# Kernel tuning notes

Hardware: AMD Instinct MI355X
Metric: run time of the kernel (lower is better)

## Reference

```python
import math
import jax, jax.numpy as jnp
from jax import lax

D_MODEL = 2048
BATCH = 2
SEQ = 16384
DEPTH = 1

CHUNK = 64
N_PREV_CHUNKS = 8
BAND = (N_PREV_CHUNKS + 1) * CHUNK
ATTN_HEADS = 8
ATTN_HEAD_DIM = 128
ATTN_WIDTH = ATTN_HEADS * ATTN_HEAD_DIM
REL_CLIP = 128
SSM_WIDTH = D_MODEL // 2
SSM_GROUP = 16
SSM_GROUPS = SSM_WIDTH // SSM_GROUP
SSM_STATE = 64
DT_MIN = 0.001
DT_MAX = 0.1
IN_SPLITS = (ATTN_WIDTH, 2 * ATTN_WIDTH, 3 * ATTN_WIDTH, 3 * ATTN_WIDTH + SSM_WIDTH,
             3 * ATTN_WIDTH + SSM_WIDTH + D_MODEL)
IN_WIDTH = 3 * ATTN_WIDTH + SSM_WIDTH + 2 * D_MODEL
PEER_HEADS = 8
PEER_NKEYS = 128
PEER_EXPERTS = PEER_NKEYS * PEER_NKEYS
PEER_HALF = 128
PEER_QDIM = 2 * PEER_HALF
PEER_TOPK = 16
PEER_BLOCK = 128
PLE_DIM = 256
LN_EPS = 1e-5


def layer_norm(x, g, b):
    xf = x.astype(jnp.float32)
    mu = jnp.mean(xf, axis=-1, keepdims=True)
    var = jnp.mean(jnp.square(xf - mu), axis=-1, keepdims=True)
    y = (xf - mu) * lax.rsqrt(var + LN_EPS)
    return (y * g + b).astype(x.dtype)


def rms_norm(x, g):
    xf = x.astype(jnp.float32)
    y = xf * lax.rsqrt(jnp.mean(jnp.square(xf), axis=-1, keepdims=True) + LN_EPS)
    return (y * g).astype(x.dtype)


def chunk_attention(q, k, v, rel_bias):
    b, s, h, dh = q.shape
    nc = s // CHUNK
    pad = N_PREV_CHUNKS * CHUNK
    kp = jnp.pad(k, ((0, 0), (pad, 0), (0, 0), (0, 0)))
    vp = jnp.pad(v, ((0, 0), (pad, 0), (0, 0), (0, 0)))
    q_pos = jnp.arange(CHUNK)
    k_pos = jnp.arange(BAND)
    rel = (pad + q_pos)[:, None] - k_pos[None, :]
    rel_idx = jnp.clip(rel, -REL_CLIP, REL_CLIP) + REL_CLIP
    bias = rel_bias[:, rel_idx].astype(jnp.float32)
    scale = dh ** -0.5
    qc = q.reshape(b, nc, CHUNK, h, dh).transpose(1, 0, 2, 3, 4)

    def one_chunk(args):
        c, qb = args
        start = c * CHUNK
        kb = lax.dynamic_slice_in_dim(kp, start, BAND, axis=1)
        vb = lax.dynamic_slice_in_dim(vp, start, BAND, axis=1)
        sc = jnp.einsum('bqhd,bkhd->bhqk', qb, kb).astype(jnp.float32) * scale + bias
        valid = (start - pad + k_pos) >= 0
        sc = jnp.where(valid, sc, -1e30)
        w = jax.nn.softmax(sc, axis=-1).astype(vb.dtype)
        return jnp.einsum('bhqk,bkhd->bqhd', w, vb)

    out = lax.map(one_chunk, (jnp.arange(nc), qc))
    return out.transpose(1, 0, 2, 3, 4).reshape(b, s, h * dh)


def _complex_affine_combine(e1, e2):
    a1r, a1i, b1r, b1i = e1
    a2r, a2i, b2r, b2i = e2
    ar = a1r * a2r - a1i * a2i
    ai = a1r * a2i + a1i * a2r
    br = a2r * b1r - a2i * b1i + b2r
    bi = a2r * b1i + a2i * b1r + b2i
    return (ar, ai, br, bi)


def s5_scan(u, lam_re, lam_im, log_dt, b_re, b_im, c_re, c_im, d_skip):
    s = u.shape[1]
    lr = lam_re.astype(jnp.float32)
    li = lam_im.astype(jnp.float32)
    dt = jnp.exp(log_dt.astype(jnp.float32))[:, None]
    mag = jnp.exp(lr * dt)
    ab_re = mag * jnp.cos(li * dt)
    ab_im = mag * jnp.sin(li * dt)
    nr = ab_re - 1.0
    ni = ab_im
    den = lr * lr + li * li
    f_re = (nr * lr + ni * li) / den
    f_im = (ni * lr - nr * li) / den
    br = b_re.astype(jnp.float32)
    bi = b_im.astype(jnp.float32)
    bb_re = f_re[..., None] * br - f_im[..., None] * bi
    bb_im = f_re[..., None] * bi + f_im[..., None] * br
    uf = u.astype(jnp.float32)
    bu_re = jnp.einsum('bsgh,gph->bsgp', uf, bb_re)
    bu_im = jnp.einsum('bsgh,gph->bsgp', uf, bb_im)
    g, p_dim = ab_re.shape
    a_re = jnp.broadcast_to(ab_re, (1, s, g, p_dim))
    a_im = jnp.broadcast_to(ab_im, (1, s, g, p_dim))
    _, _, h_re, h_im = lax.associative_scan(
        _complex_affine_combine, (a_re, a_im, bu_re, bu_im), axis=1)
    y = (jnp.einsum('ghp,bsgp->bsgh', c_re.astype(jnp.float32), h_re)
         - jnp.einsum('ghp,bsgp->bsgh', c_im.astype(jnp.float32), h_im)
         + d_skip.astype(jnp.float32) * uf)
    return y.astype(u.dtype)


def mixer(h, w_in, rel_bias, lam_re, lam_im, log_dt, b_re, b_im, c_re, c_im, d_skip,
          w_ssm_glu, w_attn_up, w_ssm_up, w_out):
    b, s, _ = h.shape
    z = h @ w_in
    q, k, v, u, g_attn, g_ssm = jnp.split(z, IN_SPLITS, axis=-1)
    hd = (b, s, ATTN_HEADS, ATTN_HEAD_DIM)
    y_attn = chunk_attention(q.reshape(hd), k.reshape(hd), v.reshape(hd), rel_bias)
    y_ssm = s5_scan(u.reshape(b, s, SSM_GROUPS, SSM_GROUP), lam_re, lam_im, log_dt,
                    b_re, b_im, c_re, c_im, d_skip).reshape(b, s, SSM_WIDTH)
    y_ssm = jax.nn.gelu(y_ssm)
    y_ssm = y_ssm * jax.nn.sigmoid(y_ssm @ w_ssm_glu)
    merged = (jax.nn.sigmoid(g_attn) * (y_attn @ w_attn_up)
              + jax.nn.sigmoid(g_ssm) * (y_ssm @ w_ssm_up))
    return merged @ w_out


def peer_ffn(h, w_q, sub_keys, u_table, v_table):
    b, s, d = h.shape
    q = (h @ w_q).reshape(b, s, PEER_HEADS, 2, PEER_HALF)
    sc = jnp.einsum('bsrch,rckh->bsrck', q, sub_keys).astype(jnp.float32)
    v_half, i_half = lax.top_k(sc, PEER_TOPK)
    cand = v_half[..., 0, :, None] + v_half[..., 1, None, :]
    cand_idx = i_half[..., 0, :, None] * PEER_NKEYS + i_half[..., 1, None, :]
    cand = cand.reshape(b, s, PEER_HEADS, PEER_TOPK * PEER_TOPK)
    cand_idx = cand_idx.reshape(b, s, PEER_HEADS, PEER_TOPK * PEER_TOPK)
    top_sc, pos = lax.top_k(cand, PEER_TOPK)
    experts = jnp.take_along_axis(cand_idx, pos, axis=-1)
    gates = jax.nn.softmax(top_sc, axis=-1)
    nb = s // PEER_BLOCK
    hb = h.reshape(b, nb, PEER_BLOCK, d).transpose(1, 0, 2, 3)
    eb = experts.reshape(b, nb, PEER_BLOCK, PEER_HEADS, PEER_TOPK).transpose(1, 0, 2, 3, 4)
    gb = gates.reshape(b, nb, PEER_BLOCK, PEER_HEADS, PEER_TOPK).transpose(1, 0, 2, 3, 4)

    def apply_block(args):
        hk, ek, gk = args
        u = u_table[ek]
        act = jax.nn.gelu(jnp.einsum('btd,btrkd->btrk', hk, u).astype(jnp.float32))
        w = (gk * act).astype(hk.dtype)
        return jnp.einsum('btrk,btrkd->btd', w, v_table[ek])

    y = lax.map(apply_block, (hb, eb, gb))
    return y.transpose(1, 0, 2, 3).reshape(b, s, d)


def setup_inputs(seed: int = 0) -> dict:
    key = jax.random.key(seed)
    ks = jax.random.split(key, 32)
    f32 = jnp.float32
    beta = (8.0 * DEPTH) ** -0.25
    nrm = lambda k, shape, sc: jax.random.normal(k, shape, f32) * sc
    L = DEPTH
    lam_im0 = jnp.broadcast_to(math.pi * jnp.arange(SSM_STATE, dtype=f32), (L, SSM_GROUPS, SSM_STATE))
    return {
        "x": nrm(ks[0], (BATCH, SEQ, D_MODEL), 1.0),
        "p": nrm(ks[1], (DEPTH, BATCH, SEQ, PLE_DIM), 1.0),
        "ln_in_g": 1.0 + nrm(ks[2], (D_MODEL,), 0.02),
        "ln_in_b": nrm(ks[3], (D_MODEL,), 0.02),
        "w_in": nrm(ks[4], (L, D_MODEL, IN_WIDTH), D_MODEL ** -0.5),
        "attn_rel_bias": nrm(ks[5], (L, ATTN_HEADS, 2 * REL_CLIP + 1), 0.1),
        "ssm_lam_re": -0.5 + nrm(ks[6], (L, SSM_GROUPS, SSM_STATE), 0.01),
        "ssm_lam_im": lam_im0 + nrm(ks[7], (L, SSM_GROUPS, SSM_STATE), 0.01),
        "ssm_log_dt": jax.random.uniform(ks[8], (L, SSM_GROUPS), f32,
                                         math.log(DT_MIN), math.log(DT_MAX)),
        "ssm_b_re": nrm(ks[9], (L, SSM_GROUPS, SSM_STATE, SSM_GROUP), (2 * SSM_GROUP) ** -0.5),
        "ssm_b_im": nrm(ks[10], (L, SSM_GROUPS, SSM_STATE, SSM_GROUP), (2 * SSM_GROUP) ** -0.5),
        "ssm_c_re": nrm(ks[11], (L, SSM_GROUPS, SSM_GROUP, SSM_STATE), SSM_STATE ** -0.5),
        "ssm_c_im": nrm(ks[12], (L, SSM_GROUPS, SSM_GROUP, SSM_STATE), SSM_STATE ** -0.5),
        "ssm_d": nrm(ks[13], (L, SSM_GROUPS, SSM_GROUP), 1.0),
        "w_ssm_glu": nrm(ks[14], (L, SSM_WIDTH, SSM_WIDTH), SSM_WIDTH ** -0.5),
        "w_attn_up": nrm(ks[15], (L, ATTN_WIDTH, D_MODEL), ATTN_WIDTH ** -0.5),
        "w_ssm_up": nrm(ks[16], (L, SSM_WIDTH, D_MODEL), SSM_WIDTH ** -0.5),
        "w_mix_out": nrm(ks[17], (L, D_MODEL, D_MODEL), beta * D_MODEL ** -0.5),
        "ln1_g": 1.0 + nrm(ks[18], (L, D_MODEL), 0.02),
        "ln1_b": nrm(ks[19], (L, D_MODEL), 0.02),
        "w_peer_q": nrm(ks[20], (L, D_MODEL, PEER_HEADS * PEER_QDIM), D_MODEL ** -0.5),
        "peer_sub_keys": nrm(ks[21], (L, PEER_HEADS, 2, PEER_NKEYS, PEER_HALF), PEER_HALF ** -0.5),
        "peer_u": nrm(ks[22], (L, PEER_EXPERTS, D_MODEL), D_MODEL ** -0.5),
        "peer_v": nrm(ks[23], (L, PEER_EXPERTS, D_MODEL), beta * PEER_HEADS ** -0.5),
        "ple_w_in": nrm(ks[24], (L, PLE_DIM, D_MODEL), PLE_DIM ** -0.5),
        "ple_norm_g": 1.0 + nrm(ks[25], (L, D_MODEL), 0.02),
        "ple_w_gate": nrm(ks[26], (L, D_MODEL, D_MODEL), D_MODEL ** -0.5),
        "ln2_g": 1.0 + nrm(ks[27], (L, D_MODEL), 0.02),
        "ln2_b": nrm(ks[28], (L, D_MODEL), 0.02),
    }


def reference(x, p, ln_in_g, ln_in_b, w_in, attn_rel_bias, ssm_lam_re, ssm_lam_im, ssm_log_dt,
              ssm_b_re, ssm_b_im, ssm_c_re, ssm_c_im, ssm_d, w_ssm_glu, w_attn_up, w_ssm_up,
              w_mix_out, ln1_g, ln1_b, w_peer_q, peer_sub_keys, peer_u, peer_v, ple_w_in,
              ple_norm_g, ple_w_gate, ln2_g, ln2_b):
    alpha = (2.0 * DEPTH) ** 0.25
    h = layer_norm(x, ln_in_g, ln_in_b)
    for i in range(DEPTH):
        mix = mixer(h, w_in[i], attn_rel_bias[i], ssm_lam_re[i], ssm_lam_im[i], ssm_log_dt[i],
                    ssm_b_re[i], ssm_b_im[i], ssm_c_re[i], ssm_c_im[i], ssm_d[i],
                    w_ssm_glu[i], w_attn_up[i], w_ssm_up[i], w_mix_out[i])
        h = layer_norm(alpha * h + mix, ln1_g[i], ln1_b[i])
        ple = rms_norm(p[i] @ ple_w_in[i], ple_norm_g[i]) * jax.nn.sigmoid(h @ ple_w_gate[i])
        ffn = peer_ffn(h, w_peer_q[i], peer_sub_keys[i], peer_u[i], peer_v[i])
        h = layer_norm(alpha * h + ffn + ple, ln2_g[i], ln2_b[i])
    return h
```

## Files before the change

### kernel.hip

```cpp
#include <hip/hip_runtime.h>
#include <hip/hip_bf16.h>
#include <hip/hip_cooperative_groups.h>
#include <cstdio>
namespace cg = cooperative_groups;

#ifndef MULTI
#define MULTI 0
#endif

typedef unsigned short u16;
using bf16x8 = __attribute__((ext_vector_type(8))) short;
using f32x4 = __attribute__((ext_vector_type(4))) float;

constexpr int T_ = 32768;
constexpr int S_ = 16384;
constexpr int D_ = 2048;
constexpr int SSM_L = 128;
constexpr int SSM_NC = S_ / SSM_L;
constexpr float ALPHA = 1.189207115002721f;
constexpr size_t MB = 1024ull * 1024ull;

constexpr size_t O_WIN = 0 * MB, O_WGLU = 32 * MB, O_WAU = 34 * MB, O_WSU = 38 * MB, O_WOUT = 42 * MB,
                 O_WPQ = 50 * MB, O_WPG = 58 * MB, O_WPIN = 66 * MB, O_SK = 67 * MB, O_BCAT = 67 * MB + 512 * 1024,
                 O_CCAT = 68 * MB, O_LAM = 68 * MB + 256 * 1024, O_UB = 70 * MB, O_VB = 134 * MB, O_SBUF = 198 * MB,
// ... 787 lines not shown
  int* HI = (int*)(P.ws + O_HI);
  float* Sc = (float*)lds;
  EPI_COORDS
  const int tid = tidx();
  for (int t = bid; t < 256 * 16; t += nb) {
    const int mt = t >> 4, rc = t & 15;
    f32x4 acc[4][4];
    ZERO_ACC(acc)
    gemm_kloop(acc, PQ + (size_t)mt * 128 * D_ + rc * 128, D_, SK + (size_t)rc * 128 * 128, 128, 128, lds);
#pragma unroll
    for (int mi = 0; mi < 4; ++mi) {
      const int m = wm * 64 + mi * 16 + lr;
#pragma unroll
      for (int ni = 0; ni < 4; ++ni) {
        const int n = wn * 64 + ni * 16 + lq * 4;
#pragma unroll
        for (int j = 0; j < 4; ++j) Sc[m * 129 + n + j] = acc[mi][ni][j];
      }
    }
    __syncthreads();
    const int tok = tid & 127, hh = tid >> 7;
    float key[16];
#pragma unroll
    for (int j = 0; j < 16; ++j) key[j] = -INFINITY;
    {
      const float* sp = Sc + tok * 129 + hh * 64;
#pragma unroll 4
      for (int k = 0; k < 64; ++k) {
        const float x = sp[k];
        const float kk = __uint_as_float((__float_as_uint(x) & ~127u) | (unsigned)(127 - (hh * 64 + k)));
#pragma unroll
        for (int j = 15; j >= 1; --j) key[j] = __builtin_amdgcn_fmed3f(key[j - 1], key[j], kk);
        key[0] = fmaxf(key[0], kk);
      }
    }
    __syncthreads();
    float* Lv = (float*)lds;
#pragma unroll
    for (int k = 0; k < 16; ++k) Lv[tid * 17 + k] = key[k];
    __syncthreads();
    if (tid < 128) {
      int ia = 0, ib = 0;
      const float* va = Lv + tid * 17; const float* vb = Lv + (tid + 128) * 17;
      float* ov = HV + ((size_t)(mt * 16 + rc) * 128 + tid) * 16;
      int* oi = HI + ((size_t)(mt * 16 + rc) * 128 + tid) * 16;
      for (int k = 0; k < 16; ++k) {
        const float a = va[ia], b = vb[ib];
        const bool ta = a >= b;
        const unsigned bits = __float_as_uint(ta ? a : b);
        ov[k] = __uint_as_float(bits & ~127u);
        oi[k] = 127 - (int)(bits & 127u);
        ia += ta ? 1 : 0; ib += ta ? 0 : 1;
      }
    }
    __syncthreads();
  }
}

__device__ void phase10(const Params& P, int bid, int nb, u16* lds) {
  int* Lx = (int*)lds + tidx() * 33;
  const float* HV = (const float*)(P.ws + O_HV);
  const int* HI = (const int*)(P.ws + O_HI);
  int* EX = (int*)(P.ws + O_EXP);
  float* GT = (float*)(P.ws + O_GATE);
  for (int i_ = bid * 256 + tidx(); i_ < T_ * 8; i_ += nb * 256) {
    const int r_ = (i_ >> 7) & 7, mt_ = i_ >> 10, tl_ = i_ & 127;
    const int i = (mt_ * 128 + tl_) * 8 + r_;
    const size_t h0 = ((size_t)(mt_ * 16 + r_ * 2) * 128 + tl_) * 16, h1 = h0 + 128 * 16;
    float v0[16], v1[16];
    int i0[16], i1[16];
#pragma unroll
    for (int q = 0; q < 4; ++q) {
      float4 a = *(const float4*)(HV + h0 + q * 4);
      float4 b = *(const float4*)(HV + h1 + q * 4);
      int4 c = *(const int4*)(HI + h0 + q * 4);
      int4 d = *(const int4*)(HI + h1 + q * 4);
      v0[q * 4] = a.x; v0[q * 4 + 1] = a.y; v0[q * 4 + 2] = a.z; v0[q * 4 + 3] = a.w;
      v1[q * 4] = b.x; v1[q * 4 + 1] = b.y; v1[q * 4 + 2] = b.z; v1[q * 4 + 3] = b.w;
      i0[q * 4] = c.x; i0[q * 4 + 1] = c.y; i0[q * 4 + 2] = c.z; i0[q * 4 + 3] = c.w;
      i1[q * 4] = d.x; i1[q * 4 + 1] = d.y; i1[q * 4 + 2] = d.z; i1[q * 4 + 3] = d.w;
    }
    float t[16];
#pragma unroll
    for (int j = 0; j < 16; ++j) t[j] = -INFINITY;
#pragma unroll
    for (int a = 0; a < 16; ++a)
#pragma unroll
      for (int b = 0; b < 16; ++b)
        if ((a + 1) * (b + 1) <= 16) {
          const float sv = v0[a] + v1[b];
#pragma unroll
          for (int j = 15; j >= 1; --j) t[j] = __builtin_amdgcn_fmed3f(t[j - 1], t[j], sv);
          t[0] = fmaxf(t[0], sv);
        }
    const float mx = t[0], thr = t[15];
    float sum = 0.f;
#pragma unroll
    for (int k = 0; k < 16; ++k) sum += __expf(t[k] - mx);
    const float inv = 1.f / sum;
    int cnt = 0;
#pragma unroll
    for (int a = 0; a < 16; ++a)
#pragma unroll
      for (int b = 0; b < 16; ++b)
        if ((a + 1) * (b + 1) <= 16) {
          const float sv = v0[a] + v1[b];
          if (sv >= thr && cnt < 16) {
            Lx[cnt] = i0[a] * 128 + i1[b];
            Lx[16 + cnt] = __float_as_int(__expf(sv - mx) * inv);
            ++cnt;
          }
        }
    asm volatile("s_waitcnt lgkmcnt(0)" ::: "memory");
#pragma unroll
    for (int q = 0; q < 4; ++q) {
      *(int4*)(EX + (size_t)i * 16 + q * 4) = int4{Lx[q * 4], Lx[q * 4 + 1], Lx[q * 4 + 2], Lx[q * 4 + 3]};
      *(float4*)(GT + (size_t)i * 16 + q * 4) =
          float4{__int_as_float(Lx[16 + q * 4]), __int_as_float(Lx[16 + q * 4 + 1]), __int_as_float(Lx[16 + q * 4 + 2]),
                 __int_as_float(Lx[16 + q * 4 + 3])};
    }
    asm volatile("s_waitcnt lgkmcnt(0)" ::: "memory");
  }
}

__device__ __forceinline__ void unpack8(uint4 u, float* f) {
  f[0] = lo2f(u.x); f[1] = hi2f(u.x); f[2] = lo2f(u.y); f[3] = hi2f(u.y);
  f[4] = lo2f(u.z); f[5] = hi2f(u.z); f[6] = lo2f(u.w); f[7] = hi2f(u.w);
}
__device__ __forceinline__ void dec16(uint4 u, float* f) {
  f32x2 a;
  a = __builtin_amdgcn_cvt_pk_f32_fp8((int)u.x, false); f[0] = a.x; f[1] = a.y;
  a = __builtin_amdgcn_cvt_pk_f32_fp8((int)u.x, true);  f[2] = a.x; f[3] = a.y;
  a = __builtin_amdgcn_cvt_pk_f32_fp8((int)u.y, false); f[4] = a.x; f[5] = a.y;
  a = __builtin_amdgcn_cvt_pk_f32_fp8((int)u.y, true);  f[6] = a.x; f[7] = a.y;
  a = __builtin_amdgcn_cvt_pk_f32_fp8((int)u.z, false); f[8] = a.x; f[9] = a.y;
  a = __builtin_amdgcn_cvt_pk_f32_fp8((int)u.z, true);  f[10] = a.x; f[11] = a.y;
  a = __builtin_amdgcn_cvt_pk_f32_fp8((int)u.w, false); f[12] = a.x; f[13] = a.y;
  a = __builtin_amdgcn_cvt_pk_f32_fp8((int)u.w, true);  f[14] = a.x; f[15] = a.y;
}
__device__ __forceinline__ void load_row_bf16(const u16* row, int lane, float* f) {
#pragma unroll
  for (int q = 0; q < 2; ++q) {
    uint4 a = *(const uint4*)(row + q * 1024 + lane * 16);
    uint4 b = *(const uint4*)(row + q * 1024 + lane * 16 + 8);
    unpack8(a, f + q * 16);
    unpack8(b, f + q * 16 + 8);
  }
}
__device__ void phase11(const Params& P, int bid, int nb) {
  const u16* H = (const u16*)(P.ws + O_H);
  const unsigned char* U8 = (const unsigned char*)(P.ws + O_U8);
  const unsigned char* V8 = (const unsigned char*)(P.ws + O_V8);
  const float* RSU = (const float*)(P.ws + O_RSU);
  const float* RSV = (const float*)(P.ws + O_RSV);
  const u16* SG = (const u16*)(P.ws + O_SG);
  const u16* E = (const u16*)(P.ws + O_E);
  const int* EX = (const int*)(P.ws + O_EXP);
  const float* GT = (const float*)(P.ws + O_GATE);
  const int lane = tidx() & 63;
  int sweep = 0;
  for (int tok = bid * 4 + (tidx() >> 6); tok < T_; tok += nb * 4, sweep ^= 1) {
    float hf[32], y[32];
    load_row_bf16(H + (size_t)tok * D_, lane, hf);
#pragma unroll
    for (int k = 0; k < 32; ++k) y[k] = 0.f;
    int ev0 = EX[(size_t)tok * 128 + lane], ev1 = EX[(size_t)tok * 128 + 64 + lane];
    float gv0 = GT[(size_t)tok * 128 + lane], gv1 = GT[(size_t)tok * 128 + 64 + lane];
    {
      int k0 = (ev0 << 7) | lane, k1 = (ev1 << 7) | (64 + lane);
#pragma unroll
      for (int kk = 2; kk <= 128; kk <<= 1) {
#pragma unroll
        for (int j = kk >> 1; j >= 1; j >>= 1) {
          if (j == 64) {
            const int lo_ = min(k0, k1), hi_ = max(k0, k1);
            k0 = lo_; k1 = hi_;
          } else {
            const int p0 = __shfl_xor(k0, j), p1 = __shfl_xor(k1, j);
            const bool lower = (lane & j) == 0;
            const bool up0 = (kk == 128) ? true : ((lane & kk) == 0);
            const bool up1 = (kk == 128) ? true : (kk == 64 ? false : ((lane & kk) == 0));
            k0 = (lower == up0) ? min(k0, p0) : max(k0, p0);
            k1 = (lower == up1) ? min(k1, p1) : max(k1, p1);
          }
        }
      }
      const int s0 = k0 & 127, s1 = k1 & 127;
      const float ga0 = __shfl(gv0, s0 & 63), gb0 = __shfl(gv1, s0 & 63);
      const float ga1 = __shfl(gv0, s1 & 63), gb1 = __shfl(gv1, s1 & 63);
      gv0 = (s0 < 64) ? ga0 : gb0;
      gv1 = (s1 < 64) ? ga1 : gb1;
      ev0 = k0 >> 7;
      ev1 = k1 >> 7;
    }
    const float ru0 = RSU[ev0], ru1 = RSU[ev1], rv0 = RSV[ev0], rv1 = RSV[ev1];
    for (int k4_ = 0; k4_ < 128; k4_ += 4) {
      const int k4 = sweep ? (124 - k4_) : k4_;
      const int src = k4 & 63;
      const bool lo = k4 < 64;
      int ee[4]; float gg[4], su[4], sv[4];
#pragma unroll
      for (int x = 0; x < 4; ++x) {
        ee[x] = __shfl(lo ? ev0 : ev1, src + x);
        gg[x] = __shfl(lo ? gv0 : gv1, src + x);
        su[x] = __shfl(lo ? ru0 : ru1, src + x);
        sv[x] = __shfl(lo ? rv0 : rv1, src + x);
      }
      uint4 uu[4][2], vv[4][2];
#pragma unroll
      for (int x = 0; x < 4; ++x)
#pragma unroll
        for (int q = 0; q < 2; ++q) {
          uu[x][q] = *(const uint4*)(U8 + (size_t)ee[x] * D_ + q * 1024 + lane * 16);
          vv[x][q] = *(const uint4*)(V8 + (size_t)ee[x] * D_ + q * 1024 + lane * 16);
        }
      float dd[4];
#pragma unroll
      for (int x = 0; x < 4; ++x) {
        float d = 0.f;
#pragma unroll
        for (int q = 0; q < 2; ++q) {
          float f[16];
          dec16(uu[x][q], f);
#pragma unroll
          for (int j = 0; j < 16; ++j) d = fmaf(f[j], hf[q * 16 + j], d);
        }
        dd[x] = d;
      }
#pragma unroll
      for (int o = 32; o >= 1; o >>= 1) {
#pragma unroll
        for (int x = 0; x < 4; ++x) dd[x] += __shfl_xor(dd[x], o);
      }
#pragma unroll
      for (int x = 0; x < 4; ++x) {
        const float w = gg[x] * gelu_tanh(dd[x] * su[x]) * sv[x];
#pragma unroll
        for (int q = 0; q < 2; ++q) {
          float f[16];
          dec16(vv[x][q], f);
#pragma unroll
          for (int j = 0; j < 16; ++j) y[q * 16 + j] = fmaf(w, f[j], y[q * 16 + j]);
        }
      }
    }
    float ef[32], sg[32];
    load_row_bf16(E + (size_t)tok * D_, lane, ef);
    load_row_bf16(SG + (size_t)tok * D_, lane, sg);
    float ss = 0.f;
#pragma unroll
    for (int k = 0; k < 32; ++k) ss += ef[k] * ef[k];
    const float rr = rsqrtf(wave_sum(ss) * (1.f / D_) + 1e-5f);
    float s1 = 0.f;
#pragma unroll
    for (int q = 0; q < 2; ++q)
#pragma unroll
      for (int j4 = 0; j4 < 4; ++j4) {
        float4 g = *(const float4*)(P.ple_g + q * 1024 + lane * 16 + j4 * 4);
        const float gq[4] = {g.x, g.y, g.z, g.w};
#pragma unroll
        for (int j = 0; j < 4; ++j) {
          const int k = q * 16 + j4 * 4 + j;
          float v = ALPHA * hf[k] + y[k] + ef[k] * rr * gq[j] * sg[k];
          y[k] = v;
          s1 += v;
        }
      }
    const float mu = wave_sum(s1) * (1.f / D_);
    float s2 = 0.f;
#pragma unroll
    for (int k = 0; k < 32; ++k) { float d = y[k] - mu; s2 += d * d; }
    const float rstd = rsqrtf(wave_sum(s2) * (1.f / D_) + 1e-5f);
#pragma unroll
    for (int q = 0; q < 2; ++q)
#pragma unroll
      for (int j4 = 0; j4 < 4; ++j4) {
        const int col = q * 1024 + lane * 16 + j4 * 4;
        const int k = q * 16 + j4 * 4;
        float4 g = *(const float4*)(P.ln2_g + col), b = *(const float4*)(P.ln2_b + col);
        float4 o;
        o.x = (y[k + 0] - mu) * rstd * g.x + b.x; o.y = (y[k + 1] - mu) * rstd * g.y + b.y;
        o.z = (y[k + 2] - mu) * rstd * g.z + b.z; o.w = (y[k + 3] - mu) * rstd * g.w + b.w;
        *(float4*)(P.out + (size_t)tok * D_ + col) = o;
      }
  }
}

constexpr size_t O_BAR = 1000 * MB;
__device__ __forceinline__ void gbar(unsigned* ctr, unsigned& epoch, unsigned nb) {
  epoch += nb;
  asm volatile("s_waitcnt vmcnt(0)" ::: "memory");
  __syncthreads();
  if (threadIdx.x == 0) {
    __builtin_amdgcn_fence(__ATOMIC_RELEASE, "agent");
    asm volatile("s_waitcnt vmcnt(0)" ::: "memory");
    __hip_atomic_fetch_add(ctr, 1u, __ATOMIC_RELAXED, __HIP_MEMORY_SCOPE_AGENT);
    while (__hip_atomic_load(ctr, __ATOMIC_RELAXED, __HIP_MEMORY_SCOPE_AGENT) < epoch) __builtin_amdgcn_s_sleep(2);
    __builtin_amdgcn_fence(__ATOMIC_ACQUIRE, "agent");
    asm volatile("s_waitcnt vmcnt(0)" ::: "memory");
  }
  __syncthreads();
}

constexpr int NPHASE = 12;

__global__ void __launch_bounds__(512, 2) mega_kernel(Params P) {
  extern __shared__ __attribute__((aligned(16))) u16 dlds[];
  cg::grid_group grid = cg::this_grid();
  const int rb = blockIdx.x, rnb = gridDim.x;
  const int half = threadIdx.x >> 8;
  const int bid = rb * 2 + half, nb = rnb * 2;
  u16* lds = dlds + half * 36864;
  unsigned* ctr = (unsigned*)(P.ws + O_BAR);
  unsigned ep = 0;
  phase0(P, bid, nb, lds); grid.sync();
  phase1(P, rb, rnb, dlds); gbar(ctr, ep, rnb);
  phase2(P, bid, nb, lds); gbar(ctr, ep, rnb);
  phase3(P, bid, nb, lds); gbar(ctr, ep, rnb);
  phase4(P, rb, rnb, dlds); gbar(ctr, ep, rnb);
  phase5(P, rb, rnb, dlds); gbar(ctr, ep, rnb);
  phase6(P, rb, rnb, dlds); gbar(ctr, ep, rnb);
  ln_rows((const float*)(P.ws + O_PRE1), P.ln1_g, P.ln1_b, (u16*)(P.ws + O_H), bid * 4 + (tidx() >> 6), nb * 4);
  gbar(ctr, ep, rnb);
  phase8(P, rb, rnb, dlds); gbar(ctr, ep, rnb);
  phase9(P, bid, nb, lds); gbar(ctr, ep, rnb);
  phase10(P, bid, nb, lds); gbar(ctr, ep, rnb);
  phase11(P, bid, nb);
}

extern "C" void kernel_launch(void* const* d_in, const int* in_sizes, int n_in, void* d_out, int out_size, void* d_ws,
                              size_t ws_size, hipStream_t stream) {
  Params p{};
  const float** pp = (const float**)&p;
  for (int i = 0; i < 29; ++i) pp[i] = (const float*)d_in[i];
  p.out = (float*)d_out;
  p.ws = (char*)d_ws;
  if (ws_size < 1001 * MB) fprintf(stderr, "workspace too small: %zu\n", ws_size);
  constexpr size_t kDynLds = 147456;
  static int grid_blocks = 0;
  if (!grid_blocks) {
    int dev = 0, cus = 0, per_cu = 0;
    (void)hipGetDevice(&dev);
    (void)hipDeviceGetAttribute(&cus, hipDeviceAttributeMultiprocessorCount, dev);
    (void)hipFuncSetAttribute((const void*)mega_kernel, hipFuncAttributeMaxDynamicSharedMemorySize, (int)kDynLds);
    (void)hipOccupancyMaxActiveBlocksPerMultiprocessor(&per_cu, mega_kernel, 512, kDynLds);
    if (per_cu > 1) per_cu = 1;
    grid_blocks = cus * per_cu;
  }
  (void)hipMemsetAsync((char*)d_ws + O_BAR, 0, 256, stream);
  void* args[] = {&p};
  hipError_t e = hipLaunchCooperativeKernel((void*)mega_kernel, dim3(grid_blocks), dim3(512), args, kDynLds, stream);
  if (e != hipSuccess) fprintf(stderr, "cooperative launch failed: %s (grid %d)\n", hipGetErrorString(e), grid_blocks);
}
```

Before: 5.828 ms.

## Replace flat global atomic barrier with hierarchical per-XCD barrier

Swaps the single-counter grid barrier between phases for a two-level barrier. Blocks first synchronise on a per-XCD counter, then one representative per XCD arrives at a top-level counter, and per-XCD generation words release the waiters. The goal is to cut cross-die atomic contention on one cache line across the 11 phase barriers. In exchange it adds spin timeouts, an LDS slot for cached counts and more complex generation arithmetic, which risks hangs or early release if a count is wrong.

```diff
diff --git a/kernel.hip b/kernel.hip
--- a/kernel.hip
+++ b/kernel.hip
@@ -1113,6 +1113,76 @@
   __syncthreads();
 }
 
+#define XB_TMO      128
+#define XB_XCNT(j)  (256  + 64 * (j))
+#define XB_XSUB(j)  (1280 + 64 * (j))
+#define XB_XGEN(j)  (2304 + 64 * (j))
+#define XB_TOP      3328
+#define XB_TOPGEN   3392
+#define XCD_BAR_WORDS 3456
+#define XB_SPIN_CAP (1u << 18)
+#define LAS __attribute__((address_space(3)))
+
+__device__ __forceinline__ unsigned xb_ld(unsigned* p)              { return __hip_atomic_load(p, __ATOMIC_RELAXED, __HIP_MEMORY_SCOPE_AGENT); }
+__device__ __forceinline__ unsigned xb_add(unsigned* p, unsigned v) { return __hip_atomic_fetch_add(p, v, __ATOMIC_RELAXED, __HIP_MEMORY_SCOPE_AGENT); }
+__device__ __forceinline__ unsigned xb_xcc_id() { return (unsigned)__builtin_amdgcn_s_getreg((3 << 11) | 20) & 0xFu; }
+#define XB_SPIN(cond, bar) do { unsigned _sp = 0; while (cond) { __builtin_amdgcn_s_sleep(1); \
+    if ((++_sp & 255u) == 0u) { if (xb_ld(&(bar)[XB_TMO])) break; if (_sp > XB_SPIN_CAP) { atomicAdd(&(bar)[XB_TMO], 1u); break; } } } } while (0)
+
+struct XcdBarrier {
+    unsigned* bar; unsigned x;
+    volatile LAS unsigned* st;
+};
+
+__device__ __forceinline__ XcdBarrier xcd_barrier_post(unsigned* bar, volatile LAS unsigned* st) {
+    XcdBarrier b; b.bar = bar; b.x = xb_xcc_id(); b.st = st;
+    if (threadIdx.x == 0) (void)xb_add(&bar[XB_XCNT(b.x)], 1u);
+    return b;
+}
+__device__ __forceinline__ void xcd_barrier_complete(unsigned* bar, unsigned x, unsigned& nloc, unsigned& nx) {
+    const unsigned G = gridDim.x * gridDim.y * gridDim.z;
+    unsigned sum, cnt, mine, sp = 0u;
+    for (;;) {
+        sum = 0u; cnt = 0u; mine = 0u;
+#pragma unroll
+        for (unsigned j = 0; j < 16; ++j) { const unsigned c = xb_ld(&bar[XB_XCNT(j)]); sum += c; cnt += (c > 0u) ? 1u : 0u; mine = (j == x) ? c : mine; }
+        if (sum == G) break;
+        __builtin_amdgcn_s_sleep(1);
+        if ((++sp & 255u) == 0u) { if (xb_ld(&bar[XB_TMO])) break; if (sp > XB_SPIN_CAP) { atomicAdd(&bar[XB_TMO], 1u); break; } }
+    }
+    nloc = mine > 0u ? mine : 1u; nx = cnt > 0u ? cnt : 1u;
+}
+
+__device__ __forceinline__ void xcd_barrier(const XcdBarrier& b) {
+    asm volatile("s_waitcnt vmcnt(0)" ::: "memory");
+    __syncthreads();
+    if (threadIdx.x == 0) {
+        unsigned* bar = b.bar;
+        __builtin_amdgcn_s_waitcnt(0);
+        unsigned nloc = b.st[0], nx = b.st[1];
+        if (nloc == 0u) { xcd_barrier_complete(bar, b.x, nloc, nx); b.st[0] = nloc; b.st[1] = nx; }
+        const unsigned old = xb_add(&bar[XB_XSUB(b.x)], 1u);
+        const unsigned gen = old / nloc;
+        if (old + 1u == (gen + 1u) * nloc) {
+            __builtin_amdgcn_fence(__ATOMIC_RELEASE, "agent");
+            asm volatile("s_waitcnt vmcnt(0)" ::: "memory");
+            const unsigned og = xb_add(&bar[XB_TOP], 1u);
+            const unsigned tg = og / nx;
+            if (og + 1u == (tg + 1u) * nx) xb_add(&bar[XB_TOPGEN], 1u);
+            else XB_SPIN(xb_ld(&bar[XB_TOPGEN]) == tg, bar);
+            __builtin_amdgcn_fence(__ATOMIC_ACQUIRE, "agent");
+            xb_add(&bar[XB_XGEN(b.x)], 1u);
+            asm volatile("s_waitcnt vmcnt(0)" ::: "memory");
+        } else {
+            XB_SPIN(xb_ld(&bar[XB_XGEN(b.x)]) == gen, bar);
+            __builtin_amdgcn_fence(__ATOMIC_ACQUIRE, "agent");
+            asm volatile("s_waitcnt vmcnt(0)" ::: "memory");
+        }
+    }
+    __syncthreads();
+}
+
+
 constexpr int NPHASE = 12;
 
 __global__ void __launch_bounds__(512, 2) mega_kernel(Params P) {
@@ -1122,20 +1192,22 @@
   const int half = threadIdx.x >> 8;
   const int bid = rb * 2 + half, nb = rnb * 2;
   u16* lds = dlds + half * 36864;
-  unsigned* ctr = (unsigned*)(P.ws + O_BAR);
-  unsigned ep = 0;
+  volatile LAS unsigned* xst = (volatile LAS unsigned*)(dlds + 73728);
+  if (threadIdx.x < 4) xst[threadIdx.x] = 0u;
+  __syncthreads();
+  XcdBarrier xb = xcd_barrier_post((unsigned*)(P.ws + O_BAR + 4096), xst);
   phase0(P, bid, nb, lds); grid.sync();
-  phase1(P, rb, rnb, dlds); gbar(ctr, ep, rnb);
-  phase2(P, bid, nb, lds); gbar(ctr, ep, rnb);
-  phase3(P, bid, nb, lds); gbar(ctr, ep, rnb);
-  phase4(P, rb, rnb, dlds); gbar(ctr, ep, rnb);
-  phase5(P, rb, rnb, dlds); gbar(ctr, ep, rnb);
-  phase6(P, rb, rnb, dlds); gbar(ctr, ep, rnb);
+  phase1(P, rb, rnb, dlds); xcd_barrier(xb);
+  phase2(P, bid, nb, lds); xcd_barrier(xb);
+  phase3(P, bid, nb, lds); xcd_barrier(xb);
+  phase4(P, rb, rnb, dlds); xcd_barrier(xb);
+  phase5(P, rb, rnb, dlds); xcd_barrier(xb);
+  phase6(P, rb, rnb, dlds); xcd_barrier(xb);
   ln_rows((const float*)(P.ws + O_PRE1), P.ln1_g, P.ln1_b, (u16*)(P.ws + O_H), bid * 4 + (tidx() >> 6), nb * 4);
-  gbar(ctr, ep, rnb);
-  phase8(P, rb, rnb, dlds); gbar(ctr, ep, rnb);
-  phase9(P, bid, nb, lds); gbar(ctr, ep, rnb);
-  phase10(P, bid, nb, lds); gbar(ctr, ep, rnb);
+  xcd_barrier(xb);
+  phase8(P, rb, rnb, dlds); xcd_barrier(xb);
+  phase9(P, bid, nb, lds); xcd_barrier(xb);
+  phase10(P, bid, nb, lds); xcd_barrier(xb);
   phase11(P, bid, nb);
 }
 
@@ -1147,7 +1219,7 @@
   p.out = (float*)d_out;
   p.ws = (char*)d_ws;
   if (ws_size < 1001 * MB) fprintf(stderr, "workspace too small: %zu\n", ws_size);
-  constexpr size_t kDynLds = 147456;
+  constexpr size_t kDynLds = 147456 + 16;
   static int grid_blocks = 0;
   if (!grid_blocks) {
     int dev = 0, cus = 0, per_cu = 0;
@@ -1158,7 +1230,7 @@
     if (per_cu > 1) per_cu = 1;
     grid_blocks = cus * per_cu;
   }
-  (void)hipMemsetAsync((char*)d_ws + O_BAR, 0, 256, stream);
+  (void)hipMemsetAsync((char*)d_ws + O_BAR, 0, 4096 + XCD_BAR_WORDS * 4, stream);
   void* args[] = {&p};
   hipError_t e = hipLaunchCooperativeKernel((void*)mega_kernel, dim3(grid_blocks), dim3(512), args, kDynLds, stream);
   if (e != hipSuccess) fprintf(stderr, "cooperative launch failed: %s (grid %d)\n", hipGetErrorString(e), grid_blocks);
```

After: 5.682 ms. 1.03x faster.
